# Kernel tuning notes

Hardware: AMD Instinct MI355X
Metric: run time of the kernel (lower is better)

## Reference

```python
import math
import jax, jax.numpy as jnp
from jax import lax

D_MODEL = 2048
BATCH = 4
SEQ = 2048
DEPTH = 2
DEC_BATCH = 128
DEC_SEQ = 8

MIX_WIDTH = D_MODEL
M_WIDTH = MIX_WIDTH // 2
M_HEADS = 4
M_DK = M_WIDTH // M_HEADS
M_DV = M_WIDTH // M_HEADS
S_WIDTH = MIX_WIDTH - M_WIDTH
S_HEADDIM = 64
S_HEADS = S_WIDTH // S_HEADDIM
S_GROUPS = 2
S_STATE = 128
S_CONV = 4
S_CONV_DIM = S_WIDTH + 2 * S_GROUPS * S_STATE
D_FF = ((8 * D_MODEL) // 3 + 127) // 128 * 128
FFN_CONV = 3
CHUNK = 64
ALPHA = (2 * DEPTH) ** 0.25
BETA = (8 * DEPTH) ** -0.25
LN_EPS = 1e-5
GN_EPS = 1e-6
SPLIT_SIZES = (M_WIDTH, M_WIDTH, M_WIDTH, M_WIDTH, M_HEADS, M_HEADS, S_WIDTH, S_CONV_DIM, S_HEADS)
IN_DIM = M_WIDTH * 4 + M_HEADS * 2 + S_WIDTH + S_CONV_DIM + S_HEADS


def split_columns(u, sizes):
    idx = []
    acc = 0
    for s in sizes[:-1]:
        acc += s
        idx.append(acc)
    return jnp.split(u, idx, axis=-1)


def layer_norm(x, g, b):
    xf = x.astype(jnp.float32)
    mu = jnp.mean(xf, axis=-1, keepdims=True)
    var = jnp.mean(jnp.square(xf - mu), axis=-1, keepdims=True)
    return ((xf - mu) * lax.rsqrt(var + LN_EPS) * g + b).astype(x.dtype)


def causal_dwconv(xp, w, bias):
    K = w.shape[0]
    T = xp.shape[1] - K + 1
    out = xp[:, 0:T] * w[0]
    for j in range(1, K):
        out = out + xp[:, j:j + T] * w[j]
    return out + bias


def chunk_len(T):
    return CHUNK if T % CHUNK == 0 else T


def to_chunks(a, L):
    B, T = a.shape[0], a.shape[1]
    return jnp.moveaxis(a.reshape((B, T // L, L) + a.shape[2:]), 1, 0)


def from_chunks(a):
    nc, B, L = a.shape[0], a.shape[1], a.shape[2]
    return jnp.moveaxis(a, 0, 1).reshape((B, nc * L) + a.shape[3:])


def mlstm_chunk(carry, inp):
    C, n, m = carry
    q, k, v, ig, lf = inp
    L = q.shape[1]
    causal = jnp.tril(jnp.ones((L, L), dtype=bool))[None, :, :, None]
    b = jnp.cumsum(lf, axis=1)
    log_w = jnp.where(causal, b[:, :, None, :] - b[:, None, :, :] + ig[:, None, :, :], -jnp.inf)
    log_inter = b + m[:, None, :]
    m_t = jnp.maximum(log_inter, jnp.max(log_w, axis=2))
    w_intra = jnp.exp(log_w - m_t[:, :, None, :])
    w_inter = jnp.exp(log_inter - m_t)
    s = jnp.einsum('bthd,bshd->btsh', q, k) * w_intra
    num = jnp.einsum('btsh,bshe->bthe', s, v) + w_inter[..., None] * jnp.einsum('bthd,bhde->bthe', q, C)
    den = jnp.sum(s, axis=2) + w_inter * jnp.einsum('bthd,bhd->bth', q, n)
    h = num / jnp.maximum(jnp.abs(den), jnp.exp(-m_t))[..., None]
    m_end = m_t[:, -1]
    w_end = jnp.exp(b[:, -1:, :] - b + ig - m_end[:, None, :])
    decay = jnp.exp(b[:, -1] + m - m_end)
    C_new = decay[..., None, None] * C + jnp.einsum('bsh,bshd,bshe->bhde', w_end, k, v)
    n_new = decay[..., None] * n + jnp.einsum('bsh,bshd->bhd', w_end, k)
    return (C_new, n_new, m_end), h


def mlstm_mixer(q, k, v, o_pre, i_pre, f_pre, b_i, b_f, norm_w, C0, n0, m0):
    f32 = jnp.float32
    B, T = q.shape[0], q.shape[1]
    q = q.reshape(B, T, M_HEADS, M_DK).astype(f32)
    k = k.reshape(B, T, M_HEADS, M_DK).astype(f32) * (M_DK ** -0.5)
    v = v.reshape(B, T, M_HEADS, M_DV).astype(f32)
    ig = (i_pre + b_i).astype(f32)
    lf = jax.nn.log_sigmoid((f_pre + b_f).astype(f32))
    L = chunk_len(T)
    xs = (to_chunks(q, L), to_chunks(k, L), to_chunks(v, L), to_chunks(ig, L), to_chunks(lf, L))
    (C, n, m), h = lax.scan(mlstm_chunk, (C0.astype(f32), n0.astype(f32), m0.astype(f32)), xs)
    h = from_chunks(h)
    mu = jnp.mean(h, axis=-1, keepdims=True)
    var = jnp.mean(jnp.square(h - mu), axis=-1, keepdims=True)
    hn = ((h - mu) * lax.rsqrt(var + GN_EPS)).reshape(B, T, M_WIDTH) * norm_w.astype(f32)
    out = hn * jax.nn.sigmoid(o_pre.astype(f32))
    return out, C, n, m


def ssd_chunk(S, inp):
    xs, dt, a, Bm, Cm = inp
    L = xs.shape[1]
    causal = jnp.tril(jnp.ones((L, L), dtype=bool))[None, :, :, None, None]
    b = jnp.cumsum(a, axis=1)
    decay = jnp.exp(jnp.where(causal, b[:, :, None] - b[:, None], -jnp.inf))
    cb = jnp.einsum('btgn,bsgn->btsg', Cm, Bm)
    mw = cb[..., None] * decay * dt[:, None]
    y = jnp.einsum('btsgh,bsghp->btghp', mw, xs) + jnp.exp(b)[..., None] * jnp.einsum('btgn,bghpn->btghp', Cm, S)
    w_end = jnp.exp(b[:, -1:] - b) * dt
    S_new = jnp.exp(b[:, -1])[..., None, None] * S + jnp.einsum('bsgh,bsgn,bsghp->bghpn', w_end, Bm, xs)
    return S_new, y


def ssd_mixer(z, xbc, dt_pre, conv_w, conv_b, dt_bias, A_log, D_skip, norm_w, S0, conv0):
    f32 = jnp.float32
    B, T = z.shape[0], z.shape[1]
    HG = S_HEADS // S_GROUPS
    xp = jnp.concatenate([conv0.astype(xbc.dtype), xbc], axis=1)
    conv_new = xp[:, -(S_CONV - 1):]
    xbc = jax.nn.silu(causal_dwconv(xp, conv_w, conv_b)).astype(f32)
    xs, Bm, Cm = jnp.split(xbc, [S_WIDTH, S_WIDTH + S_GROUPS * S_STATE], axis=-1)
    xs = xs.reshape(B, T, S_GROUPS, HG, S_HEADDIM)
    Bm = Bm.reshape(B, T, S_GROUPS, S_STATE)
    Cm = Cm.reshape(B, T, S_GROUPS, S_STATE)
    dt = jax.nn.softplus(dt_pre.astype(f32) + dt_bias.astype(f32)).reshape(B, T, S_GROUPS, HG)
    A = -jnp.exp(A_log.astype(f32)).reshape(S_GROUPS, HG)
    a = dt * A
    L = chunk_len(T)
    S0 = S0.astype(f32).reshape(B, S_GROUPS, HG, S_HEADDIM, S_STATE)
    inp = (to_chunks(xs, L), to_chunks(dt, L), to_chunks(a, L), to_chunks(Bm, L), to_chunks(Cm, L))
    S, y = lax.scan(ssd_chunk, S0, inp)
    y = from_chunks(y) + D_skip.astype(f32).reshape(S_GROUPS, HG)[..., None] * xs
    g = (y.reshape(B, T, S_WIDTH) * jax.nn.silu(z.astype(f32))).reshape(B, T, S_GROUPS, S_WIDTH // S_GROUPS)
    g = g * lax.rsqrt(jnp.mean(jnp.square(g), axis=-1, keepdims=True) + GN_EPS)
    out = g.reshape(B, T, S_WIDTH) * norm_w.astype(f32)
    return out, S.reshape(B, S_HEADS, S_HEADDIM, S_STATE), conv_new


def conv_ffn(x, w_up, conv_w, conv_b, w_down, buf):
    up = x @ w_up
    xp = jnp.concatenate([buf.astype(up.dtype), up], axis=1)
    buf_new = xp[:, -(FFN_CONV - 1):]
    c = causal_dwconv(xp, conv_w, conv_b)
    g, val = jnp.split(c, 2, axis=-1)
    return (jax.nn.silu(g) * val) @ w_down, buf_new


def layer(x, st, p):
    C0, n0, m0, S0, sconv0, fconv0 = st
    (w_in, b_i, b_f, m_norm_w, s_conv_w, s_conv_b, dt_bias, A_log, D_skip, s_norm_w, w_out,
     ln1_g, ln1_b, w_up, f_conv_w, f_conv_b, w_down, ln2_g, ln2_b) = p
    u = x @ w_in
    q, k, v, o_pre, i_pre, f_pre, z, xbc, dt_pre = split_columns(u, SPLIT_SIZES)
    h_m, C, n, m = mlstm_mixer(q, k, v, o_pre, i_pre, f_pre, b_i, b_f, m_norm_w, C0, n0, m0)
    h_s, S, sconv = ssd_mixer(z, xbc, dt_pre, s_conv_w, s_conv_b, dt_bias, A_log, D_skip, s_norm_w, S0, sconv0)
    mix = jnp.concatenate([h_m, h_s], axis=-1).astype(x.dtype) @ w_out
    x = layer_norm(ALPHA * x + mix, ln1_g, ln1_b)
    f, fconv = conv_ffn(x, w_up, f_conv_w, f_conv_b, w_down, fconv0)
    x = layer_norm(ALPHA * x + f, ln2_g, ln2_b)
    return x, (C, n, m, S, sconv, fconv)


def trunk(x, states, params):
    new = [[] for _ in states]
    for l in range(DEPTH):
        st_l = tuple(s[l] for s in states)
        p_l = tuple(w[l] for w in params)
        x, ns = layer(x, st_l, p_l)
        for j in range(len(ns)):
            new[j].append(ns[j])
    return x, tuple(jnp.stack(a, axis=0) for a in new)


def setup_inputs(seed: int = 0) -> dict:
    key = jax.random.key(seed)
    ks = iter(jax.random.split(key, 40))
    f32 = jnp.float32

    def nrm(shape, scale):
        return scale * jax.random.normal(next(ks), shape, f32)

    x_prompt = nrm((BATCH, SEQ, D_MODEL), 1.0)
    x_sample = nrm((DEC_BATCH, DEC_SEQ, D_MODEL), 1.0)
    state_mlstm_C = nrm((DEPTH, DEC_BATCH, M_HEADS, M_DK, M_DV), 0.5)
    state_mlstm_n = nrm((DEPTH, DEC_BATCH, M_HEADS, M_DK), 0.5)
    state_mlstm_m = nrm((DEPTH, DEC_BATCH, M_HEADS), 1.0)
    state_ssm = nrm((DEPTH, DEC_BATCH, S_HEADS, S_HEADDIM, S_STATE), 0.5)
    state_ssm_conv = nrm((DEPTH, DEC_BATCH, S_CONV - 1, S_CONV_DIM), 1.0)
    state_ffn_conv = nrm((DEPTH, DEC_BATCH, FFN_CONV - 1, 2 * D_FF), 1.0)
    w_in = nrm((DEPTH, D_MODEL, IN_DIM), D_MODEL ** -0.5)
    mlstm_b_i = nrm((DEPTH, M_HEADS), 0.1)
    mlstm_b_f = jnp.linspace(3.0, 6.0, M_HEADS, dtype=f32)[None, :] + nrm((DEPTH, M_HEADS), 0.1)
    mlstm_norm_w = 1.0 + nrm((DEPTH, M_WIDTH), 0.02)
    ssm_conv_w = nrm((DEPTH, S_CONV, S_CONV_DIM), S_CONV ** -0.5)
    ssm_conv_b = nrm((DEPTH, S_CONV_DIM), 0.02)
    dt0 = jnp.exp(jax.random.uniform(next(ks), (DEPTH, S_HEADS), f32, math.log(1e-3), math.log(1e-1)))
    ssm_dt_bias = dt0 + jnp.log(-jnp.expm1(-dt0))
    ssm_A_log = jnp.log(jax.random.uniform(next(ks), (DEPTH, S_HEADS), f32, 1.0, 16.0))
    ssm_D = 1.0 + nrm((DEPTH, S_HEADS), 0.1)
    ssm_norm_w = 1.0 + nrm((DEPTH, S_WIDTH), 0.02)
    w_out = nrm((DEPTH, MIX_WIDTH, D_MODEL), BETA * MIX_WIDTH ** -0.5)
    ln1_g = 1.0 + nrm((DEPTH, D_MODEL), 0.02)
    ln1_b = nrm((DEPTH, D_MODEL), 0.02)
    ffn_w_up = nrm((DEPTH, D_MODEL, 2 * D_FF), D_MODEL ** -0.5)
    ffn_conv_w = nrm((DEPTH, FFN_CONV, 2 * D_FF), FFN_CONV ** -0.5)
    ffn_conv_b = nrm((DEPTH, 2 * D_FF), 0.02)
    ffn_w_down = nrm((DEPTH, D_FF, D_MODEL), BETA * D_FF ** -0.5)
    ln2_g = 1.0 + nrm((DEPTH, D_MODEL), 0.02)
    ln2_b = nrm((DEPTH, D_MODEL), 0.02)
    return {'x_prompt': x_prompt, 'x_sample': x_sample,
            'state_mlstm_C': state_mlstm_C, 'state_mlstm_n': state_mlstm_n, 'state_mlstm_m': state_mlstm_m,
            'state_ssm': state_ssm, 'state_ssm_conv': state_ssm_conv, 'state_ffn_conv': state_ffn_conv,
            'w_in': w_in, 'mlstm_b_i': mlstm_b_i, 'mlstm_b_f': mlstm_b_f, 'mlstm_norm_w': mlstm_norm_w,
            'ssm_conv_w': ssm_conv_w, 'ssm_conv_b': ssm_conv_b, 'ssm_dt_bias': ssm_dt_bias,
# ... rest of the reference not shown
```

## Files before the change

kernel.hip:

```cpp
#include <hip/hip_runtime.h>
#include <hip/hip_cooperative_groups.h>
#include <cstdio>
namespace cg = cooperative_groups;

#ifndef MK_MULTI
#define MK_MULTI 0
#endif
#ifndef PROBE_REP
#define PROBE_REP -99
#endif
#ifndef PROBE_SYNCS
#define PROBE_SYNCS 0
#endif

#define DEV __device__ __forceinline__
#define LAS __attribute__((address_space(3)))
typedef unsigned short bf16_t;
typedef short bf16x8 __attribute__((ext_vector_type(8)));
typedef float f32x4 __attribute__((ext_vector_type(4)));
typedef float f32x2 __attribute__((ext_vector_type(2)));
typedef unsigned u32x4 __attribute__((ext_vector_type(4)));
typedef unsigned u32x2 __attribute__((ext_vector_type(2)));

constexpr int D = 2048, NPR = 8192, NSM = 1024, NTOK = 9216, INP = 6912, IN_DIM = 6680, DFF = 5504, DFF2 = 11008;
// ... 49 lines not shown
    const float* w_in; const float* b_i; const float* b_f; const float* m_norm_w; const float* s_conv_w; const float* s_conv_b; const float* dt_bias; const float* A_log; const float* D_skip;
    const float* s_norm_w; const float* w_out; const float* ln1_g; const float* ln1_b; const float* w_up; const float* f_conv_w; const float* f_conv_b; const float* w_down; const float* ln2_g; const float* ln2_b;
    float* out; unsigned char* ws; int ph_lo, ph_hi;
};

DEV float bf2f(bf16_t v) { return __uint_as_float(((unsigned)v) << 16); }
DEV bf16_t f2bf(float f) { unsigned u = __float_as_uint(f); u += 0x7FFFu + ((u >> 16) & 1u); return (bf16_t)(u >> 16); }
DEV unsigned pk2(float lo, float hi) { return (unsigned)f2bf(lo) | ((unsigned)f2bf(hi) << 16); }
DEV float bflo(unsigned w) { return __uint_as_float(w << 16); }
DEV float bfhi(unsigned w) { return __uint_as_float(w & 0xffff0000u); }
DEV float sigmoidf_(float x) { return __builtin_amdgcn_rcpf(1.0f + __expf(-x)); }
DEV float siluf_(float x) { return x * sigmoidf_(x); }
DEV float softplusf_(float x) { return fmaxf(x, 0.f) + log1pf(expf(-fabsf(x))); }
DEV float logsigf_(float x) { return fminf(x, 0.f) - log1pf(expf(-fabsf(x))); }
DEV float wave_sum(float v) {
#pragma unroll
    for (int o = 32; o >= 1; o >>= 1) v += __shfl_xor(v, o);
    return v; }
DEV float wave_max(float v) {
#pragma unroll
    for (int o = 32; o >= 1; o >>= 1) v = fmaxf(v, __shfl_xor(v, o));
    return v; }
DEV float wave_incl_sum(float v, int lane) {
#pragma unroll
    for (int o = 1; o < 64; o <<= 1) { float t = __shfl_up(v, o); if (lane >= o) v += t; }
    return v; }
DEV float wave_incl_max(float v, int lane) {
#pragma unroll
    for (int o = 1; o < 64; o <<= 1) { float t = __shfl_up(v, o); if (lane >= o) v = fmaxf(v, t); }
    return v; }
DEV f32x4 mfma16(bf16x8 a, bf16x8 b, f32x4 c) { return __builtin_amdgcn_mfma_f32_16x16x32_bf16(a, b, c, 0, 0, 0); }
DEV void unpack8(uint4 x, float (&f)[8]) { f[0] = bflo(x.x); f[1] = bfhi(x.x); f[2] = bflo(x.y); f[3] = bfhi(x.y); f[4] = bflo(x.z); f[5] = bfhi(x.z); f[6] = bflo(x.w); f[7] = bfhi(x.w); }

typedef short s16x4 __attribute__((ext_vector_type(4)));
DEV bf16x8 tr_frag(const bf16_t* T, int pitch, int krow0, int col0, int lane) {
    const int g = lane >> 4, q = (lane & 15) >> 2, pl = lane & 3;
    const bf16_t* a0 = T + (krow0 + 8 * g + q) * pitch + col0 + 4 * pl;
    const s16x4 lo = __builtin_amdgcn_ds_read_tr16_b64_v4i16((LAS s16x4*)a0);
    const s16x4 hi = __builtin_amdgcn_ds_read_tr16_b64_v4i16((LAS s16x4*)(a0 + 4 * pitch));
    return (bf16x8){lo[0], lo[1], lo[2], lo[3], hi[0], hi[1], hi[2], hi[3]};
}

namespace pg8 {
constexpr int BM = 256, BK = 64, HALF = 128, HTB = HALF * BK * 2, STAGE_BYTES = 8 * HTB, NXCD = 8, WGM = 8;
DEV int lds_byte(int r, int c) { const int st = (r >> 4) * 2 + (c >> 5), rr = r & 15, cc = c & 31, ob = rr * 64 + cc * 2; return st * 1024 + (ob ^ (((ob >> 9) & 1) << 5)); }
DEV void stage_rc(int b, int& R, int& C) { const int st = b / 1024, sb = b % 1024, swz = sb ^ (((sb >> 9) & 1) << 5); R = (st >> 1) * 16 + swz / 64; C = (st & 1) * 32 + (swz % 64) / 2; }
DEV int perm32(int rho) { const int n = rho >> 4, i = rho & 15; return 8 * (i >> 2) + 4 * n + (i & 3); }
struct Unit { int pm, pn, k0, nt, ks; };
struct Gemm { const bf16_t* A; const bf16_t* Bt; int M, N, K; };
struct StaticOrder {
    int nM, nN, nwg, G, c, ntk;
    DEV void init(int M, int N, int K, int G_, int c_) { nM = M / BM; nN = N / BM; nwg = nM * nN; G = G_; c = c_; ntk = K / BK; }
    DEV bool next(int i, Unit& u) const {
        const long L = (long)i * G + c; if (L >= nwg) return false;
        int wgid = (int)L; { const int q = nwg / NXCD, r = nwg % NXCD, xcd = wgid % NXCD, off = wgid / NXCD; wgid = (xcd < r ? xcd * (q + 1) : r * (q + 1) + (xcd - r) * q) + off; }
        const int nig = WGM * nN, gid = wgid / nig, fm = gid * WGM, gsz = (nM - fm) < WGM ? (nM - fm) : WGM;
        u.pm = fm + ((wgid % nig) % gsz); u.pn = (wgid % nig) / gsz; u.k0 = 0; u.nt = ntk; u.ks = -1; return true;
    }
};
struct TailSplitOrder {
    StaticOrder so; int c, ntk;
    DEV void init(int K, int c_) { so.init(NPR, D, K, 256, c_); c = c_; ntk = K / BK; }
    DEV bool next(int i, Unit& u) const {
        if (i == 0) return so.next(0, u);
        if (i > 1) return false;
        const int tt = c >> 3, ks = c & 7; u.pm = 32 + (tt >> 3); u.pn = tt & 7; u.ks = ks;
        const int pairs = ntk >> 1, base = pairs >> 3, rem = pairs & 7;
        const int p0 = ks * base + (ks < rem ? ks : rem), np = base + (ks < rem ? 1 : 0);
        u.k0 = p0 * 128; u.nt = np * 2; return true;
    }
};
DEV unsigned cvt_pk_bf16(float lo, float hi) { unsigned r; asm volatile("v_cvt_pk_bf16_f32 %0, %1, %2" : "=v"(r) : "v"(lo), "v"(hi)); return r; }
struct EpiF32 {
    static constexpr bool PERM = false;
    float* C; int ldc; float* part;
    DEV void operator()(const f32x4 (&acc)[2][2][4][2], const Unit& u, int wr, int wc, int fr, int fq) const {
        const int row0 = u.pm * BM + wr * 64 + fr, col0 = u.pn * BM + wc * 32 + 4 * fq;
        float* Cb = u.ks < 0 ? C : part + (size_t)u.ks * NSM * D - (size_t)NPR * ldc;
#pragma unroll
        for (int ai = 0; ai < 2; ++ai)
#pragma unroll
            for (int m = 0; m < 4; ++m) { float* rowp = Cb + (size_t)(row0 + ai * HALF + m * 16) * ldc + col0;
#pragma unroll
                for (int bj = 0; bj < 2; ++bj)
#pragma unroll
                    for (int n = 0; n < 2; ++n) *(f32x4*)(rowp + bj * HALF + n * 16) = acc[ai][bj][m][n]; }
    }
};
struct EpiBf16 {
    static constexpr bool PERM = true;
    bf16_t* O; int ldc;
    DEV void operator()(const f32x4 (&acc)[2][2][4][2], const Unit& u, int wr, int wc, int fr, int fq) const {
        const int row0 = u.pm * BM + wr * 64 + fr; const int col0 = u.pn * BM + wc * 32 + 8 * fq;
#pragma unroll
        for (int ai = 0; ai < 2; ++ai)
#pragma unroll
            for (int m = 0; m < 4; ++m) { bf16_t* rowp = O + (size_t)(row0 + ai * HALF + m * 16) * ldc + col0;
#pragma unroll
                for (int bj = 0; bj < 2; ++bj) { const f32x4 v0 = acc[ai][bj][m][0], v1 = acc[ai][bj][m][1];
                    u32x4 w; w.x = cvt_pk_bf16(v0[0], v0[1]); w.y = cvt_pk_bf16(v0[2], v0[3]); w.z = cvt_pk_bf16(v1[0], v1[1]); w.w = cvt_pk_bf16(v1[2], v1[3]);
                    *(u32x4*)(rowp + bj * HALF) = w; } }
    }
};

template <class Epi, class Sched>
DEV void gemm_phase(LAS unsigned char* lds, const Gemm g, const Sched& S, const Epi& E) {
    int tid_ = threadIdx.x; asm volatile("" : "+v"(tid_)); const int tid = tid_, wid = __builtin_amdgcn_readfirstlane(tid >> 6), lane = tid & 63, wr = wid >> 2, wc = wid & 3, fr = lane & 15, fq = lane >> 4;
    const int K = g.K;
    unsigned voffA[2], voffB[2];
#pragma unroll
    for (int i = 0; i < 2; ++i) { int R, C; stage_rc(tid * 16 + i * 8192, R, C); const int Rb = Epi::PERM ? ((R & ~31) + perm32(R & 31)) : R;
        voffA[i] = (unsigned)(R * K + C) * 2u; voffB[i] = (unsigned)(Rb * K + C) * 2u; }
    const size_t kstep = (size_t)(BK * 2);
    const size_t hstep = (size_t)HALF * K * 2;
    const size_t tstep = 2 * hstep;
    const unsigned ldsw = (unsigned)wid * 1024u;
    const int aoff = lds_byte(wr * 64 + fr, fq * 8), boff = lds_byte(wc * 32 + fr, fq * 8);
#define PG8_SA(b, h) (((b) * 2 + (h)) * HTB)
#define PG8_SB(b, h) ((4 + (b) * 2 + (h)) * HTB)
#define PG8_STAGE(bufoff, gbase, voff) do { _Pragma("unroll") for (int _i = 0; _i < 2; ++_i) \
        __builtin_amdgcn_global_load_lds((const unsigned*)((const char*)(gbase) + (voff)[_i]), (LAS unsigned*)(lds + (bufoff) + ldsw + _i * 8192), 16, 0, 0); } while (0)
#define PG8_LDA(dst, b, h) do { _Pragma("unroll") for (int m = 0; m < 4; ++m) _Pragma("unroll") for (int k = 0; k < 2; ++k) dst[m][k] = *(const LAS bf16x8*)(lds + PG8_SA(b, h) + aoff + m * 2048 + k * 1024); } while (0)
#define PG8_LDB(dst, b, h) do { _Pragma("unroll") for (int n = 0; n < 2; ++n) _Pragma("unroll") for (int k = 0; k < 2; ++k) dst[n][k] = *(const LAS bf16x8*)(lds + PG8_SB(b, h) + boff + n * 2048 + k * 1024); } while (0)
#define PG8_MMA(ai, bj, At, Bt) do { __builtin_amdgcn_s_setprio(1); _Pragma("unroll") for (int m = 0; m < 4; ++m) _Pragma("unroll") for (int n = 0; n < 2; ++n) _Pragma("unroll") for (int k = 0; k < 2; ++k) \
        acc[ai][bj][m][n] = __builtin_amdgcn_mfma_f32_16x16x32_bf16(Bt[n][k], At[m][k], acc[ai][bj][m][n], 0, 0, 0); __builtin_amdgcn_s_setprio(0); } while (0)
#define PG8_WAIT_V(n) asm volatile("s_waitcnt vmcnt(" #n ")" ::: "memory")
#define PG8_WAIT_L(n) asm volatile("s_waitcnt lgkmcnt(" #n ")" ::: "memory")
#define PG8_BAR __builtin_amdgcn_s_barrier()
#define PG8_SCHED __builtin_amdgcn_sched_barrier(0)
    Unit cur, nxt; int ui = 0;
    if (!S.next(0, cur)) return;
    f32x4 acc[2][2][4][2];
#pragma unroll
    for (int a = 0; a < 2; ++a)
#pragma unroll
        for (int b = 0; b < 2; ++b)
#pragma unroll
            for (int m = 0; m < 4; ++m)
#pragma unroll
                for (int n = 0; n < 2; ++n) acc[a][b][m][n] = (f32x4){0.f, 0.f, 0.f, 0.f};
    bf16x8 At[4][2], B0[2][2], B1[2][2];
    const char* cA = (const char*)g.A + (size_t)cur.pm * tstep + (size_t)cur.k0 * 2; const char* cB = (const char*)g.Bt + (size_t)cur.pn * tstep + (size_t)cur.k0 * 2;
    PG8_STAGE(PG8_SB(0, 0), cB, voffB); PG8_STAGE(PG8_SA(0, 0), cA, voffA); PG8_STAGE(PG8_SB(0, 1), cB + hstep, voffB); PG8_STAGE(PG8_SA(0, 1), cA + hstep, voffA);
    if (wr == 1) PG8_BAR;
    PG8_WAIT_V(4); PG8_BAR;
    PG8_STAGE(PG8_SB(1, 0), cB + kstep, voffB); PG8_STAGE(PG8_SA(1, 0), cA + kstep, voffA); PG8_STAGE(PG8_SB(1, 1), cB + hstep + kstep, voffB);
// ... 194 lines not shown
            u32x4 wv; wv.x = pk2(run[0], run[1]); wv.y = pk2(run[2], run[3]); wv.z = pk2(run[4], run[5]); wv.w = pk2(run[6], run[7]);
            *(u32x4*)(Cp + (size_t)c * 65536) = wv;
        }
    }
    {
        float* o = p.out + O_PC + (size_t)(l * 16 + bh) * 65536;
        const int e = (int)(e0 >> 8), d0 = (int)(e0 & 255);
#pragma unroll
        for (int i = 0; i < 8; ++i) o[(d0 + i) * 256 + e] = run[i];
    }
    if (slab == 0 && tid < 256) {
        float r = 0.f;
        const float* nl = (const float*)(p.ws + WS_NLOC) + (size_t)bh * 32 * 256 + tid;
        float* ns = (float*)(p.ws + WS_NST) + (size_t)bh * 32 * 256 + tid;
        for (int c = 0; c < 32; ++c) { r = fA[c] * r + fB[c] * nl[c * 256]; ns[c * 256] = r; }
        p.out[O_PN + (size_t)(l * 16 + bh) * 256 + tid] = r;
    }
    __syncthreads();
}

DEV void ssd_scan(const P& p, int l, int unit, unsigned char* lds) {
    int tid_ = threadIdx.x; asm volatile("" : "+v"(tid_)); const int bhd = unit >> 1, slab = unit & 1, tid = tid_;
    float* dec = (float*)lds;
    if (tid < 32) dec[tid] = expf(((const float*)(p.ws + WS_SBSUM))[bhd * 32 + tid]);
    __syncthreads();
    const size_t e0 = (size_t)slab * 4096 + tid * 8;
    float run[8];
#pragma unroll
    for (int i = 0; i < 8; ++i) run[i] = 0.f;
    const float* Sp = (const float*)(p.ws + WS_SBUF) + (size_t)bhd * 32 * 8192 + e0;
    bf16_t* Tp = (bf16_t*)(p.ws + WS_ST) + (size_t)bhd * 32 * 8192 + e0;
#pragma unroll 1
    for (int cb = 0; cb < 32; cb += 8) {
        f32x4 xx[8][2];
#pragma unroll
        for (int j = 0; j < 8; ++j) { xx[j][0] = __builtin_nontemporal_load((const f32x4*)(Sp + (size_t)(cb + j) * 8192)); xx[j][1] = __builtin_nontemporal_load((const f32x4*)(Sp + (size_t)(cb + j) * 8192 + 4)); }
#pragma unroll
        for (int j = 0; j < 8; ++j) {
            const int c = cb + j;
            const float a = dec[c];
#pragma unroll
            for (int i = 0; i < 4; ++i) { run[i] = a * run[i] + xx[j][0][i]; run[4 + i] = a * run[4 + i] + xx[j][1][i]; }
            u32x4 wv; wv.x = pk2(run[0], run[1]); wv.y = pk2(run[2], run[3]); wv.z = pk2(run[4], run[5]); wv.w = pk2(run[6], run[7]);
            *(u32x4*)(Tp + (size_t)c * 8192) = wv;
        }
    }
    float* o = p.out + O_PS + (size_t)(l * 64 + bhd) * 8192 + e0;
    *(f32x4*)o = (f32x4){run[0], run[1], run[2], run[3]}; *(f32x4*)(o + 4) = (f32x4){run[4], run[5], run[6], run[7]};
    __syncthreads();
}

DEV void convstate_copy(const P& p, int l, int unit) {
    const bf16_t* Ub = (const bf16_t*)(p.ws + WS_U);
    for (int i = threadIdx.x; i < 3 * 1536; i += NTHR) {
        const int j = i / 1536, ch = i % 1536;
        if (unit < 4) p.out[O_PSC + ((size_t)(l * 4 + unit) * 3 + j) * 1536 + ch] = bf2f(Ub[(size_t)(unit * 2048 + 2045 + j) * INP + UXS + ch]);
        else { const int b = unit - 4; p.out[O_SSC + ((size_t)(l * 128 + b) * 3 + j) * 1536 + ch] = bf2f(Ub[(size_t)(NPR + b * 8 + 5 + j) * INP + UXS + ch]); }
    }
}

DEV void mlstm_out(const P& p, int l, int unit, unsigned char* lds) {
    const int bh = unit >> 5, c = unit & 31, b = bh >> 2, h = bh & 3;
    int tid_ = threadIdx.x; asm volatile("" : "+v"(tid_)); const int tid = tid_, lane = tid & 63, w = tid >> 6, fr = lane & 15, fq = lane >> 4;
    const int r0 = b * 2048 + c * 64;
    const bf16_t* U = (const bf16_t*)(p.ws + WS_U) + (size_t)r0 * INP;
    bf16_t* Qs = (bf16_t*)lds;
    bf16_t* Ks = Qs + 64 * 264;
    bf16_t* V = Ks + 64 * 264;
    bf16_t* Ss = V + 64 * 272;
    float* fl = (float*)(lds + 113664);
    float* bsh = fl; float* ash = fl + 64; float* mth = fl + 128; float* wint = fl + 192; float* rdn = fl + 256; float* qn = fl + 320; float* nprev = fl + 384; float* red = fl + 640;
    float* stat = fl + 1152;
    if (w == 0) {
        const float ig = bf2f(U[(size_t)lane * INP + UIG + h]) + p.b_i[l * 4 + h];
        const float lf = logsigf_(bf2f(U[(size_t)lane * INP + UFG + h]) + p.b_f[l * 4 + h]);
        const float bs = wave_incl_sum(lf, lane);
        const float a = ig - bs;
        const float cm = wave_incl_max(a, lane);
        const float mprev = c > 0 ? ((const float*)(p.ws + WS_MST))[bh * 32 + c - 1] : 0.f;
        const float mt = bs + fmaxf(mprev, cm);
        bsh[lane] = bs; ash[lane] = a; mth[lane] = mt; wint[lane] = expf(bs + mprev - mt);
    }
    if (tid >= 256) { const int d = tid - 256; nprev[d] = c > 0 ? ((const float*)(p.ws + WS_NST))[(size_t)(bh * 32 + c - 1) * 256 + d] : 0.f; }
#pragma unroll
    for (int i = 0; i < 4; ++i) {
        const int it = tid + 512 * i, s_ = it >> 5, d8 = (it & 31) * 8;
        *(uint4*)(Qs + s_ * 264 + d8) = *(const uint4*)(U + (size_t)s_ * INP + UQ + h * 256 + d8);
        *(uint4*)(Ks + s_ * 264 + d8) = *(const uint4*)(U + (size_t)s_ * INP + UK + h * 256 + d8);
        *(uint4*)(V + s_ * 272 + d8) = *(const uint4*)(U + (size_t)s_ * INP + UV + h * 256 + d8);
    }
    __syncthreads();
    {
        const int mt_ = w >> 1, nt0 = (w & 1) * 2;
        f32x4 sacc[2] = {(f32x4){0.f, 0.f, 0.f, 0.f}, (f32x4){0.f, 0.f, 0.f, 0.f}};
#pragma unroll
        for (int k0 = 0; k0 < 256; k0 += 32) {
            const bf16x8 a = *(const bf16x8*)(Qs + (16 * mt_ + fr) * 264 + k0 + fq * 8);
#pragma unroll
            for (int n = 0; n < 2; ++n) { const bf16x8 bb = *(const bf16x8*)(Ks + (16 * (nt0 + n) + fr) * 264 + k0 + fq * 8); sacc[n] = mfma16(a, bb, sacc[n]); }
        }
#pragma unroll
        for (int n = 0; n < 2; ++n)
#pragma unroll
            for (int j = 0; j < 4; ++j) {
                const int t = 16 * mt_ + fq * 4 + j, s_ = 16 * (nt0 + n) + fr;
                const float val = (s_ <= t) ? sacc[n][j] * expf(bsh[t] - mth[t] + ash[s_]) : 0.f;
                Ss[t * 72 + s_] = f2bf(val);
// ... 490 lines not shown
            f32x4 o0 = s0 * dA, o1 = s1 * dA;
#pragma unroll
            for (int s = 0; s < 8; ++s) {
                const float xv = s < 4 ? xw0[s & 3] : xw1[s & 3];
                const f32x4 bm0 = *(const f32x4*)(Bmf + s * 128 + n0), bm1 = *(const f32x4*)(Bmf + s * 128 + n0 + 4);
                o0 += bm0 * xv; o1 += bm1 * xv;
            }
            __builtin_nontemporal_store(o0, (f32x4*)(So + pp * 128 + n0)); __builtin_nontemporal_store(o1, (f32x4*)(So + pp * 128 + n0 + 4));
        }
        asm volatile("" ::: "memory");
    }
    const float dsk = p.D_skip[l * 16 + head];
    float gts[4][4];
#pragma unroll
    for (int j = 0; j < 4; ++j) {
        const int t = (fq & 1) * 4 + j;
        const float eb = expf(bsh[w * 8 + t]);
        float ssq = 0.f;
#pragma unroll
        for (int nt = 0; nt < 4; ++nt) {
            const int hp = 64 * w + 16 * nt + fr;
            float y = eb * acc[nt][j] + dsk * xs[t * 512 + hp];
#pragma unroll
            for (int s = 0; s < 8; ++s) y += MW[(w * 8 + t) * 8 + s] * xs[s * 512 + hp];
            const float z = bf2f(U[(size_t)t * INP + UZ + g * 512 + hp]);
            const float gt = y * siluf_(z);
            gts[nt][j] = gt; ssq += gt * gt;
        }
        ssq += __shfl_xor(ssq, 1); ssq += __shfl_xor(ssq, 2); ssq += __shfl_xor(ssq, 4); ssq += __shfl_xor(ssq, 8);
        if (fr == 0 && fq < 2) red[t * 8 + w] = ssq;
    }
    __syncthreads();
    if (tid < 8) { float s = 0.f;
#pragma unroll
        for (int i = 0; i < 8; ++i) s += red[tid * 8 + i];
        stat[tid] = rsqrtf(s * (1.0f / 512.0f) + 1e-6f); }
    __syncthreads();
    if (fq < 2) {
        bf16_t* MX = (bf16_t*)(p.ws + WS_MIXIN);
#pragma unroll
        for (int j = 0; j < 4; ++j) {
            const int t = fq * 4 + j;
#pragma unroll
            for (int nt = 0; nt < 4; ++nt) {
                const int ch = g * 512 + 64 * w + 16 * nt + fr;
                MX[(size_t)(r0 + t) * D + 1024 + ch] = f2bf(gts[nt][j] * stat[t] * p.s_norm_w[l * 1024 + ch]);
            }
        }
    }
    __syncthreads();
}

DEV void phase_ln(const P& p, int l, int which) {
    const int lane = threadIdx.x & 63, w = threadIdx.x >> 6;
    const float* gam = (which ? p.ln2_g : p.ln1_g) + l * D; const float* bet = (which ? p.ln2_b : p.ln1_b) + l * D;
    const float* mix = (const float*)(p.ws + WS_MIXF);
    float* xf = (float*)(p.ws + WS_XF); bf16_t* xb = (bf16_t*)(p.ws + WS_XB);
    const bool first = (l == 0 && which == 0), lastp = (l == 1 && which == 1), split = (gridDim.x == 256);
    for (int r = blockIdx.x * 8 + w; r < NTOK; r += gridDim.x * 8) {
        const float* src = first ? (r < NPR ? p.x_prompt + (size_t)r * D : p.x_sample + (size_t)(r - NPR) * D) : xf + (size_t)r * D;
        float* dst = lastp ? p.out + (size_t)r * D : xf + (size_t)r * D;
        f32x4 y[8]; float s = 0.f;
#pragma unroll
        for (int i = 0; i < 8; ++i) { const int cidx = i * 256 + lane * 4;
            f32x4 mv;
            if (split && r >= NPR) { const float* pp = (const float*)(p.ws + WS_PART) + (size_t)(r - NPR) * D + cidx; mv = *(const f32x4*)pp;
#pragma unroll
                for (int k = 1; k < 8; ++k) mv += *(const f32x4*)(pp + (size_t)k * NSM * D); }
            else mv = *(const f32x4*)(mix + (size_t)r * D + cidx);
            y[i] = *(const f32x4*)(src + cidx) * ALPHA + mv; s += (y[i][0] + y[i][1]) + (y[i][2] + y[i][3]); }
        const float mu = wave_sum(s) * (1.0f / D);
        float q = 0.f;
#pragma unroll
        for (int i = 0; i < 8; ++i) { y[i] = y[i] - mu; q += (y[i][0] * y[i][0] + y[i][1] * y[i][1]) + (y[i][2] * y[i][2] + y[i][3] * y[i][3]); }
        const float rs = rsqrtf(wave_sum(q) * (1.0f / D) + 1e-5f);
#pragma unroll
        for (int i = 0; i < 8; ++i) { const int cidx = i * 256 + lane * 4;
            const f32x4 o = y[i] * rs * *(const f32x4*)(gam + cidx) + *(const f32x4*)(bet + cidx);
            *(f32x4*)(dst + cidx) = o;
            u32x2 wv; wv.x = pk2(o[0], o[1]); wv.y = pk2(o[2], o[3]);
            *(u32x2*)(xb + (size_t)r * D + cidx) = wv; }
    }
}

DEV void phase_ffn_gate(const P& p, int l) {
    const bf16_t* up = (const bf16_t*)(p.ws + WS_UP); bf16_t* act = (bf16_t*)(p.ws + WS_ACT);
    const float* fw = p.f_conv_w + (size_t)l * 3 * DFF2; const float* fb = p.f_conv_b + (size_t)l * DFF2;
    const int total = (NTOK / 8) * (DFF / 8);
    for (int it = blockIdx.x * NTHR + threadIdx.x; it < total; it += gridDim.x * NTHR) {
        const int rb = it / (DFF / 8), j8 = (it % (DFF / 8)) * 8, r0 = rb * 8;
        const bool smp = r0 >= NPR; const int t0 = smp ? 0 : (r0 & 2047); const int sb = (r0 - NPR) >> 3;
        float wg[3][8], wv[3][8], bg[8], bv[8];
#pragma unroll
        for (int k = 0; k < 3; ++k) {
            const f32x4 a0 = *(const f32x4*)(fw + k * DFF2 + j8), a1 = *(const f32x4*)(fw + k * DFF2 + j8 + 4), c0 = *(const f32x4*)(fw + k * DFF2 + DFF + j8), c1 = *(const f32x4*)(fw + k * DFF2 + DFF + j8 + 4);
#pragma unroll
            for (int i = 0; i < 4; ++i) { wg[k][i] = a0[i]; wg[k][4 + i] = a1[i]; wv[k][i] = c0[i]; wv[k][4 + i] = c1[i]; }
        }
        { const f32x4 a0 = *(const f32x4*)(fb + j8), a1 = *(const f32x4*)(fb + j8 + 4), c0 = *(const f32x4*)(fb + DFF + j8), c1 = *(const f32x4*)(fb + DFF + j8 + 4);
#pragma unroll
          for (int i = 0; i < 4; ++i) { bg[i] = a0[i]; bg[4 + i] = a1[i]; bv[i] = c0[i]; bv[4 + i] = c1[i]; } }
        float g0[8], g1[8], v0[8], v1[8];
        if (t0 > 0) {
            unpack8(*(const uint4*)(up + (size_t)(r0 - 2) * DFF2 + j8), g0); unpack8(*(const uint4*)(up + (size_t)(r0 - 2) * DFF2 + DFF + j8), v0);
            unpack8(*(const uint4*)(up + (size_t)(r0 - 1) * DFF2 + j8), g1); unpack8(*(const uint4*)(up + (size_t)(r0 - 1) * DFF2 + DFF + j8), v1);
        } else if (smp) {
            const float* bp = p.st_fconv + (size_t)(l * 128 + sb) * 2 * DFF2;
            const f32x4 a0 = *(const f32x4*)(bp + j8), a1 = *(const f32x4*)(bp + j8 + 4), c0 = *(const f32x4*)(bp + DFF + j8), c1 = *(const f32x4*)(bp + DFF + j8 + 4);
            const f32x4 d0 = *(const f32x4*)(bp + DFF2 + j8), d1 = *(const f32x4*)(bp + DFF2 + j8 + 4), e0 = *(const f32x4*)(bp + DFF2 + DFF + j8), e1 = *(const f32x4*)(bp + DFF2 + DFF + j8 + 4);
#pragma unroll
            for (int i = 0; i < 4; ++i) { g0[i] = a0[i]; g0[4 + i] = a1[i]; v0[i] = c0[i]; v0[4 + i] = c1[i]; g1[i] = d0[i]; g1[4 + i] = d1[i]; v1[i] = e0[i]; v1[4 + i] = e1[i]; }
        } else {
#pragma unroll
            for (int i = 0; i < 8; ++i) { g0[i] = 0.f; g1[i] = 0.f; v0[i] = 0.f; v1[i] = 0.f; }
        }
#pragma unroll
        for (int rr = 0; rr < 8; ++rr) {
            float g2[8], v2[8];
            unpack8(*(const uint4*)(up + (size_t)(r0 + rr) * DFF2 + j8), g2); unpack8(*(const uint4*)(up + (size_t)(r0 + rr) * DFF2 + DFF + j8), v2);
            float o[8];
#pragma unroll
            for (int i = 0; i < 8; ++i) {
                const float ag = bg[i] + wg[0][i] * g0[i] + wg[1][i] * g1[i] + wg[2][i] * g2[i];
                const float av = bv[i] + wv[0][i] * v0[i] + wv[1][i] * v1[i] + wv[2][i] * v2[i];
                o[i] = ag * __builtin_amdgcn_rcpf(1.0f + __expf(-ag)) * av;
                g0[i] = g1[i]; g1[i] = g2[i]; v0[i] = v1[i]; v1[i] = v2[i];
            }
            u32x4 wv4; wv4.x = pk2(o[0], o[1]); wv4.y = pk2(o[2], o[3]); wv4.z = pk2(o[4], o[5]); wv4.w = pk2(o[6], o[7]);
            *(u32x4*)(act + (size_t)(r0 + rr) * DFF + j8) = wv4;
        }
    }
    const int tot2 = 132 * 2 * (DFF2 / 8);
    for (int it = blockIdx.x * NTHR + threadIdx.x; it < tot2; it += gridDim.x * NTHR) {
        const int c8 = (it % (DFF2 / 8)) * 8, rr = it / (DFF2 / 8), j = rr & 1, sq = rr >> 1;
        float* o; size_t row;
        if (sq < 4) { o = p.out + O_PFC + ((size_t)(l * 4 + sq) * 2 + j) * DFF2 + c8; row = (size_t)sq * 2048 + 2046 + j; }
        else { const int b = sq - 4; o = p.out + O_SFC + ((size_t)(l * 128 + b) * 2 + j) * DFF2 + c8; row = (size_t)NPR + b * 8 + 6 + j; }
        float xf[8]; unpack8(*(const uint4*)(up + row * DFF2 + c8), xf);
        *(f32x4*)o = (f32x4){xf[0], xf[1], xf[2], xf[3]}; *(f32x4*)(o + 4) = (f32x4){xf[4], xf[5], xf[6], xf[7]};
    }
}


#define XB_TMO      128
#define XB_XCNT(j)  (256  + 64 * (j))
#define XB_XSUB(j)  (1280 + 64 * (j))
#define XB_XGEN(j)  (2304 + 64 * (j))
#define XB_TOP      3328
#define XB_TOPGEN   3392
#define XCD_BAR_WORDS 3456
#define XB_SPIN_CAP (1u << 20)
DEV unsigned xb_ld(unsigned* p)              { return __hip_atomic_load(p, __ATOMIC_RELAXED, __HIP_MEMORY_SCOPE_AGENT); }
DEV unsigned xb_add(unsigned* p, unsigned v) { return __hip_atomic_fetch_add(p, v, __ATOMIC_RELAXED, __HIP_MEMORY_SCOPE_AGENT); }
DEV unsigned xb_xcc_id() { return (unsigned)__builtin_amdgcn_s_getreg((3 << 11) | 20) & 0xFu; }
#define XB_SPIN(cond, bar) do { unsigned _sp = 0; while (cond) { __builtin_amdgcn_s_sleep(1); \
    if ((++_sp & 255u) == 0u) { if (xb_ld(&(bar)[XB_TMO])) break; if (_sp > XB_SPIN_CAP) { atomicAdd(&(bar)[XB_TMO], 1u); break; } } } } while (0)
struct XcdBarrier { unsigned* bar; unsigned x; volatile LAS unsigned* st; };
DEV XcdBarrier xcd_barrier_post(unsigned* bar, volatile LAS unsigned* st) {
    XcdBarrier b; b.bar = bar; b.x = xb_xcc_id(); b.st = st;
    if (threadIdx.x == 0) (void)xb_add(&bar[XB_XCNT(b.x)], 1u);
    return b;
}
DEV void xcd_barrier_complete(unsigned* bar, unsigned x, unsigned& nloc, unsigned& nx) {
    const unsigned G = gridDim.x * gridDim.y * gridDim.z;
    unsigned sum, cnt, mine, sp = 0u;
    for (;;) {
        sum = 0u; cnt = 0u; mine = 0u;
#pragma unroll
        for (unsigned j = 0; j < 16; ++j) { const unsigned c = xb_ld(&bar[XB_XCNT(j)]); sum += c; cnt += (c > 0u) ? 1u : 0u; mine = (j == x) ? c : mine; }
        if (sum == G) break;
        __builtin_amdgcn_s_sleep(1);
        if ((++sp & 255u) == 0u) { if (xb_ld(&bar[XB_TMO])) break; if (sp > XB_SPIN_CAP) { atomicAdd(&bar[XB_TMO], 1u); break; } }
    }
    nloc = mine > 0u ? mine : 1u; nx = cnt > 0u ? cnt : 1u;
}
DEV void xcd_barrier(const XcdBarrier& b) {
    asm volatile("s_waitcnt vmcnt(0)" ::: "memory");
    __syncthreads();
    if (threadIdx.x == 0) {
        unsigned* bar = b.bar;
        __builtin_amdgcn_s_waitcnt(0);
        unsigned nloc = b.st[0], nx = b.st[1];
        if (nloc == 0u) { xcd_barrier_complete(bar, b.x, nloc, nx); b.st[0] = nloc; b.st[1] = nx; }
        const unsigned old = xb_add(&bar[XB_XSUB(b.x)], 1u);
        const unsigned gen = old / nloc;
        if (old + 1u == (gen + 1u) * nloc) {
            __builtin_amdgcn_fence(__ATOMIC_RELEASE, "agent");
            asm volatile("s_waitcnt vmcnt(0)" ::: "memory");
            const unsigned og = xb_add(&bar[XB_TOP], 1u);
            const unsigned tg = og / nx;
            if (og + 1u == (tg + 1u) * nx) xb_add(&bar[XB_TOPGEN], 1u);
            else XB_SPIN(xb_ld(&bar[XB_TOPGEN]) == tg, bar);
            __builtin_amdgcn_fence(__ATOMIC_ACQUIRE, "agent");
            xb_add(&bar[XB_XGEN(b.x)], 1u);
            asm volatile("s_waitcnt vmcnt(0)" ::: "memory");
        } else {
            XB_SPIN(xb_ld(&bar[XB_XGEN(b.x)]) == gen, bar);
            __builtin_amdgcn_fence(__ATOMIC_ACQUIRE, "agent");
            asm volatile("s_waitcnt vmcnt(0)" ::: "memory");
        }
    }
    __syncthreads();
}

constexpr int NPHASE = 21;
DEV void run_phase(const P& p, int l, int q, unsigned char* lds) {
    int bid = blockIdx.x, G = gridDim.x; asm volatile("" : "+s"(bid), "+s"(G));
    if (q == 0) {
        pg8::Gemm g{(const bf16_t*)(p.ws + WS_XB), (const bf16_t*)(p.ws + WS_WIN) + (size_t)l * INP * D, NTOK, INP, D};
        pg8::StaticOrder S; S.init(NTOK, INP, D, G, bid);
        pg8::EpiBf16 E{(bf16_t*)(p.ws + WS_U), INP};
        pg8::gemm_phase<pg8::EpiBf16, pg8::StaticOrder>((LAS unsigned char*)lds, g, S, E);
    } else if (q == 1) {
        const int par = bid & 1;
#pragma unroll 1
        for (int half = 0; half < 2; ++half) {
            if ((half ^ par) == 0) {
                for (int u = bid; u < 512; u += G) smp_mlstm(p, l, u, lds);
                for (int u = bid; u < 256; u += G) smp_ssd(p, l, u, lds);
            } else {
                for (int u = bid; u < 512; u += G) mlstm_local(p, l, u, lds);
                for (int u = bid; u < 256; u += G) ssd_local(p, l, u, lds);
            }
        }
    } else if (q == 2) {
        for (int u = bid; u < 256; u += G) mlstm_scan(p, l, u, lds);
        for (int u = bid; u < 128; u += G) ssd_scan(p, l, u, lds);
        for (int u = bid; u < 132; u += G) convstate_copy(p, l, u);
    } else if (q == 3) {
        for (int u = bid; u < 512; u += G) mlstm_out(p, l, u, lds);
        for (int u = bid; u < 256; u += G) ssd_out(p, l, u, lds);
    } else if (q == 4) {
        pg8::Gemm g{(const bf16_t*)(p.ws + WS_MIXIN), (const bf16_t*)(p.ws + WS_WOUT) + (size_t)l * D * D, NTOK, D, D};
        pg8::EpiF32 E{(float*)(p.ws + WS_MIXF), D, (float*)(p.ws + WS_PART)};
        if (G == 256) { pg8::TailSplitOrder S; S.init(D, bid); pg8::gemm_phase<pg8::EpiF32, pg8::TailSplitOrder>((LAS unsigned char*)lds, g, S, E); }
        else { pg8::StaticOrder S; S.init(NTOK, D, D, G, bid); pg8::gemm_phase<pg8::EpiF32, pg8::StaticOrder>((LAS unsigned char*)lds, g, S, E); }
    } else if (q == 5) {
        phase_ln(p, l, 0);
    } else if (q == 6) {
        pg8::Gemm g{(const bf16_t*)(p.ws + WS_XB), (const bf16_t*)(p.ws + WS_WUP) + (size_t)l * DFF2 * D, NTOK, DFF2, D};
        pg8::StaticOrder S; S.init(NTOK, DFF2, D, G, bid);
        pg8::EpiBf16 E{(bf16_t*)(p.ws + WS_UP), DFF2};
        pg8::gemm_phase<pg8::EpiBf16, pg8::StaticOrder>((LAS unsigned char*)lds, g, S, E);
    } else if (q == 7) {
        phase_ffn_gate(p, l);
    } else if (q == 8) {
        pg8::Gemm g{(const bf16_t*)(p.ws + WS_ACT), (const bf16_t*)(p.ws + WS_WDN) + (size_t)l * D * DFF, NTOK, D, DFF};
        pg8::EpiF32 E{(float*)(p.ws + WS_MIXF), D, (float*)(p.ws + WS_PART)};
        if (G == 256) { pg8::TailSplitOrder S; S.init(DFF, bid); pg8::gemm_phase<pg8::EpiF32, pg8::TailSplitOrder>((LAS unsigned char*)lds, g, S, E); }
        else { pg8::StaticOrder S; S.init(NTOK, D, DFF, G, bid); pg8::gemm_phase<pg8::EpiF32, pg8::StaticOrder>((LAS unsigned char*)lds, g, S, E); }
    } else {
        phase_ln(p, l, 1);
    }
}
#if MK_MULTI
template <int T> __global__ void __launch_bounds__(NTHR, 2) k_unit(P p) {
    extern __shared__ __attribute__((aligned(16))) unsigned char lds[];
    const int l = p.ph_lo; int bid = blockIdx.x, G = gridDim.x;
    if (T == 11) for (int u = bid; u < 512; u += G) smp_mlstm(p, l, u, lds);
    if (T == 12) for (int u = bid; u < 256; u += G) smp_ssd(p, l, u, lds);
    if (T == 13) for (int u = bid; u < 512; u += G) mlstm_local(p, l, u, lds);
    if (T == 14) for (int u = bid; u < 256; u += G) ssd_local(p, l, u, lds);
    if (T == 31) for (int u = bid; u < 512; u += G) mlstm_out(p, l, u, lds);
    if (T == 32) for (int u = bid; u < 256; u += G) ssd_out(p, l, u, lds);
    if (T == 21) for (int u = bid; u < 256; u += G) mlstm_scan(p, l, u, lds);
    if (T == 22) for (int u = bid; u < 128; u += G) ssd_scan(p, l, u, lds);
}
template <int Q> __global__ void __launch_bounds__(NTHR, 2) k_phase(P p) {
    extern __shared__ __attribute__((aligned(16))) unsigned char lds[];
    if (Q < 0) phase_prologue(p, lds); else run_phase(p, p.ph_lo, Q, lds);
}
#else
__global__ void __launch_bounds__(NTHR, 2) mk_fwd(P p) {
    extern __shared__ __attribute__((aligned(16))) unsigned char lds[];
    cg::grid_group grid = cg::this_grid();
    if (p.ph_hi < 0) grid.sync();
    if (threadIdx.x < 4) ((unsigned*)(lds + LDS_BYTES - 16))[threadIdx.x] = 0u;
    __syncthreads();
    (void)xcd_barrier_post((unsigned*)(p.ws + WS_BAR), (volatile LAS unsigned*)(lds + LDS_BYTES - 16));
#define GSYNC() do { XcdBarrier b_; b_.bar = (unsigned*)(p.ws + WS_BAR); b_.x = xb_xcc_id(); b_.st = (volatile LAS unsigned*)(lds + LDS_BYTES - 16); xcd_barrier(b_); } while (0)
    phase_prologue(p, lds);
#pragma unroll 1
    for (int l = 0; l < 2; ++l) {
        GSYNC(); run_phase(p, l, 0, lds);
        GSYNC(); run_phase(p, l, 1, lds);
        GSYNC(); run_phase(p, l, 2, lds);
        GSYNC(); run_phase(p, l, 3, lds);
        GSYNC(); run_phase(p, l, 4, lds);
        GSYNC(); run_phase(p, l, 5, lds);
        GSYNC(); run_phase(p, l, 6, lds);
        GSYNC(); run_phase(p, l, 7, lds);
        GSYNC(); run_phase(p, l, 8, lds);
        GSYNC(); run_phase(p, l, 9, lds);
    }
    for (int i = 0; i < PROBE_SYNCS; ++i) GSYNC();
}
#endif

extern "C" void kernel_launch(void* const* d_in, const int* in_sizes, int n_in, void* d_out, int out_size, void* d_ws, size_t ws_size, hipStream_t stream) {
    static int grid = 0;
    if (grid == 0) {
        if (n_in != 27 || ws_size < WS_END) { fprintf(stderr, "kernel_launch: unexpected n_in %d or ws_size %zu (need %zu)\n", n_in, ws_size, (size_t)WS_END); grid = -1; return; }
        int dev = 0, cus = 0, per_cu = 0;
// ... 49 lines not shown
```

Measured before the change: 3.158 ms.

## Store GEMM mixer outputs and residual stream in bf16 instead of fp32

The W_out and FFN-down GEMMs now write bf16 through the bf16 epilogue, with the split-K tail partials still kept in fp32. LayerNorm reads the residual from the bf16 copy and no longer keeps an fp32 residual buffer. This halves the traffic for the mixer outputs and for reading and writing the residual. The cost is bf16 rounding on the residual stream and on the GEMM outputs between layers, which may reduce accuracy. Small tweaks to the thread index and unit initialisation are also included.

Result: faster. 3.093 ms (-2.1%).

```diff
diff --git a/kernel.hip b/kernel.hip
--- a/kernel.hip
+++ b/kernel.hip
@@ -125,6 +125,7 @@
     int nM, nN, nwg, G, c, ntk;
     DEV void init(int M, int N, int K, int G_, int c_) { nM = M / BM; nN = N / BM; nwg = nM * nN; G = G_; c = c_; ntk = K / BK; }
     DEV bool next(int i, Unit& u) const {
+        u.pm = 0; u.pn = 0; u.k0 = 0; u.nt = 4; u.ks = -1;
         const long L = (long)i * G + c; if (L >= nwg) return false;
         int wgid = (int)L; { const int q = nwg / NXCD, r = nwg % NXCD, xcd = wgid % NXCD, off = wgid / NXCD; wgid = (xcd < r ? xcd * (q + 1) : r * (q + 1) + (xcd - r) * q) + off; }
         const int nig = WGM * nN, gid = wgid / nig, fm = gid * WGM, gsz = (nM - fm) < WGM ? (nM - fm) : WGM;
@@ -135,6 +136,7 @@
     StaticOrder so; int c, ntk;
     DEV void init(int K, int c_) { so.init(NPR, D, K, 256, c_); c = c_; ntk = K / BK; }
     DEV bool next(int i, Unit& u) const {
+        u.pm = 0; u.pn = 0; u.k0 = 0; u.nt = 4; u.ks = -1;
         if (i == 0) return so.next(0, u);
         if (i > 1) return false;
         const int tt = c >> 3, ks = c & 7; u.pm = 32 + (tt >> 3); u.pn = tt & 7; u.ks = ks;
@@ -162,9 +164,19 @@
 };
 struct EpiBf16 {
     static constexpr bool PERM = true;
-    bf16_t* O; int ldc;
+    bf16_t* O; int ldc; float* part;
     DEV void operator()(const f32x4 (&acc)[2][2][4][2], const Unit& u, int wr, int wc, int fr, int fq) const {
         const int row0 = u.pm * BM + wr * 64 + fr; const int col0 = u.pn * BM + wc * 32 + 8 * fq;
+        if (u.ks >= 0) {
+            float* pb = part + (size_t)u.ks * NSM * ldc + (size_t)(row0 - NPR) * ldc + col0;
+#pragma unroll
+            for (int ai = 0; ai < 2; ++ai)
+#pragma unroll
+                for (int m = 0; m < 4; ++m)
+#pragma unroll
+                    for (int bj = 0; bj < 2; ++bj) { float* q = pb + (size_t)(ai * HALF + m * 16) * ldc + bj * HALF; *(f32x4*)q = acc[ai][bj][m][0]; *(f32x4*)(q + 4) = acc[ai][bj][m][1]; }
+            return;
+        }
 #pragma unroll
         for (int ai = 0; ai < 2; ++ai)
 #pragma unroll
@@ -465,7 +477,8 @@
 
 DEV void convstate_copy(const P& p, int l, int unit) {
     const bf16_t* Ub = (const bf16_t*)(p.ws + WS_U);
-    for (int i = threadIdx.x; i < 3 * 1536; i += NTHR) {
+    int tid_ = threadIdx.x; asm volatile("" : "+v"(tid_));
+    for (int i = tid_; i < 3 * 1536; i += NTHR) {
         const int j = i / 1536, ch = i % 1536;
         if (unit < 4) p.out[O_PSC + ((size_t)(l * 4 + unit) * 3 + j) * 1536 + ch] = bf2f(Ub[(size_t)(unit * 2048 + 2045 + j) * INP + UXS + ch]);
         else { const int b = unit - 4; p.out[O_SSC + ((size_t)(l * 128 + b) * 3 + j) * 1536 + ch] = bf2f(Ub[(size_t)(NPR + b * 8 + 5 + j) * INP + UXS + ch]); }
@@ -1062,23 +1075,24 @@
 }
 
 DEV void phase_ln(const P& p, int l, int which) {
-    const int lane = threadIdx.x & 63, w = threadIdx.x >> 6;
+    int tid_ = threadIdx.x; asm volatile("" : "+v"(tid_));
+    const int lane = tid_ & 63, w = tid_ >> 6;
     const float* gam = (which ? p.ln2_g : p.ln1_g) + l * D; const float* bet = (which ? p.ln2_b : p.ln1_b) + l * D;
-    const float* mix = (const float*)(p.ws + WS_MIXF);
-    float* xf = (float*)(p.ws + WS_XF); bf16_t* xb = (bf16_t*)(p.ws + WS_XB);
+    const bf16_t* mix = (const bf16_t*)(p.ws + WS_MIXF);
+    bf16_t* xb = (bf16_t*)(p.ws + WS_XB);
     const bool first = (l == 0 && which == 0), lastp = (l == 1 && which == 1), split = (gridDim.x == 256);
     for (int r = blockIdx.x * 8 + w; r < NTOK; r += gridDim.x * 8) {
-        const float* src = first ? (r < NPR ? p.x_prompt + (size_t)r * D : p.x_sample + (size_t)(r - NPR) * D) : xf + (size_t)r * D;
-        float* dst = lastp ? p.out + (size_t)r * D : xf + (size_t)r * D;
         f32x4 y[8]; float s = 0.f;
 #pragma unroll
         for (int i = 0; i < 8; ++i) { const int cidx = i * 256 + lane * 4;
-            f32x4 mv;
+            f32x4 xv, mv;
+            if (first) xv = *(const f32x4*)((r < NPR ? p.x_prompt + (size_t)r * D : p.x_sample + (size_t)(r - NPR) * D) + cidx);
+            else { const uint2 t = *(const uint2*)(xb + (size_t)r * D + cidx); xv = (f32x4){bflo(t.x), bfhi(t.x), bflo(t.y), bfhi(t.y)}; }
             if (split && r >= NPR) { const float* pp = (const float*)(p.ws + WS_PART) + (size_t)(r - NPR) * D + cidx; mv = *(const f32x4*)pp;
 #pragma unroll
                 for (int k = 1; k < 8; ++k) mv += *(const f32x4*)(pp + (size_t)k * NSM * D); }
-            else mv = *(const f32x4*)(mix + (size_t)r * D + cidx);
-            y[i] = *(const f32x4*)(src + cidx) * ALPHA + mv; s += (y[i][0] + y[i][1]) + (y[i][2] + y[i][3]); }
+            else { const uint2 t = *(const uint2*)(mix + (size_t)r * D + cidx); mv = (f32x4){bflo(t.x), bfhi(t.x), bflo(t.y), bfhi(t.y)}; }
+            y[i] = xv * ALPHA + mv; s += (y[i][0] + y[i][1]) + (y[i][2] + y[i][3]); }
         const float mu = wave_sum(s) * (1.0f / D);
         float q = 0.f;
 #pragma unroll
@@ -1087,9 +1101,8 @@
 #pragma unroll
         for (int i = 0; i < 8; ++i) { const int cidx = i * 256 + lane * 4;
             const f32x4 o = y[i] * rs * *(const f32x4*)(gam + cidx) + *(const f32x4*)(bet + cidx);
-            *(f32x4*)(dst + cidx) = o;
-            u32x2 wv; wv.x = pk2(o[0], o[1]); wv.y = pk2(o[2], o[3]);
-            *(u32x2*)(xb + (size_t)r * D + cidx) = wv; }
+            if (lastp) *(f32x4*)(p.out + (size_t)r * D + cidx) = o;
+            else { u32x2 wv; wv.x = pk2(o[0], o[1]); wv.y = pk2(o[2], o[3]); *(u32x2*)(xb + (size_t)r * D + cidx) = wv; } }
     }
 }
 
@@ -1097,7 +1110,8 @@
     const bf16_t* up = (const bf16_t*)(p.ws + WS_UP); bf16_t* act = (bf16_t*)(p.ws + WS_ACT);
     const float* fw = p.f_conv_w + (size_t)l * 3 * DFF2; const float* fb = p.f_conv_b + (size_t)l * DFF2;
     const int total = (NTOK / 8) * (DFF / 8);
-    for (int it = blockIdx.x * NTHR + threadIdx.x; it < total; it += gridDim.x * NTHR) {
+    int tid_ = threadIdx.x; asm volatile("" : "+v"(tid_));
+    for (int it = blockIdx.x * NTHR + tid_; it < total; it += gridDim.x * NTHR) {
         const int rb = it / (DFF / 8), j8 = (it % (DFF / 8)) * 8, r0 = rb * 8;
         const bool smp = r0 >= NPR; const int t0 = smp ? 0 : (r0 & 2047); const int sb = (r0 - NPR) >> 3;
         float wg[3][8], wv[3][8], bg[8], bv[8];
@@ -1141,7 +1155,7 @@
         }
     }
     const int tot2 = 132 * 2 * (DFF2 / 8);
-    for (int it = blockIdx.x * NTHR + threadIdx.x; it < tot2; it += gridDim.x * NTHR) {
+    for (int it = blockIdx.x * NTHR + tid_; it < tot2; it += gridDim.x * NTHR) {
         const int c8 = (it % (DFF2 / 8)) * 8, rr = it / (DFF2 / 8), j = rr & 1, sq = rr >> 1;
         float* o; size_t row;
         if (sq < 4) { o = p.out + O_PFC + ((size_t)(l * 4 + sq) * 2 + j) * DFF2 + c8; row = (size_t)sq * 2048 + 2046 + j; }
@@ -1219,7 +1233,7 @@
     if (q == 0) {
         pg8::Gemm g{(const bf16_t*)(p.ws + WS_XB), (const bf16_t*)(p.ws + WS_WIN) + (size_t)l * INP * D, NTOK, INP, D};
         pg8::StaticOrder S; S.init(NTOK, INP, D, G, bid);
-        pg8::EpiBf16 E{(bf16_t*)(p.ws + WS_U), INP};
+        pg8::EpiBf16 E{(bf16_t*)(p.ws + WS_U), INP, nullptr};
         pg8::gemm_phase<pg8::EpiBf16, pg8::StaticOrder>((LAS unsigned char*)lds, g, S, E);
     } else if (q == 1) {
         const int par = bid & 1;
@@ -1242,23 +1256,23 @@
         for (int u = bid; u < 256; u += G) ssd_out(p, l, u, lds);
     } else if (q == 4) {
         pg8::Gemm g{(const bf16_t*)(p.ws + WS_MIXIN), (const bf16_t*)(p.ws + WS_WOUT) + (size_t)l * D * D, NTOK, D, D};
-        pg8::EpiF32 E{(float*)(p.ws + WS_MIXF), D, (float*)(p.ws + WS_PART)};
-        if (G == 256) { pg8::TailSplitOrder S; S.init(D, bid); pg8::gemm_phase<pg8::EpiF32, pg8::TailSplitOrder>((LAS unsigned char*)lds, g, S, E); }
-        else { pg8::StaticOrder S; S.init(NTOK, D, D, G, bid); pg8::gemm_phase<pg8::EpiF32, pg8::StaticOrder>((LAS unsigned char*)lds, g, S, E); }
+        pg8::EpiBf16 E{(bf16_t*)(p.ws + WS_MIXF), D, (float*)(p.ws + WS_PART)};
+        if (G == 256) { pg8::TailSplitOrder S; S.init(D, bid); pg8::gemm_phase<pg8::EpiBf16, pg8::TailSplitOrder>((LAS unsigned char*)lds, g, S, E); }
+        else { pg8::StaticOrder S; S.init(NTOK, D, D, G, bid); pg8::gemm_phase<pg8::EpiBf16, pg8::StaticOrder>((LAS unsigned char*)lds, g, S, E); }
     } else if (q == 5) {
         phase_ln(p, l, 0);
     } else if (q == 6) {
         pg8::Gemm g{(const bf16_t*)(p.ws + WS_XB), (const bf16_t*)(p.ws + WS_WUP) + (size_t)l * DFF2 * D, NTOK, DFF2, D};
         pg8::StaticOrder S; S.init(NTOK, DFF2, D, G, bid);
-        pg8::EpiBf16 E{(bf16_t*)(p.ws + WS_UP), DFF2};
+        pg8::EpiBf16 E{(bf16_t*)(p.ws + WS_UP), DFF2, nullptr};
         pg8::gemm_phase<pg8::EpiBf16, pg8::StaticOrder>((LAS unsigned char*)lds, g, S, E);
     } else if (q == 7) {
         phase_ffn_gate(p, l);
     } else if (q == 8) {
         pg8::Gemm g{(const bf16_t*)(p.ws + WS_ACT), (const bf16_t*)(p.ws + WS_WDN) + (size_t)l * D * DFF, NTOK, D, DFF};
-        pg8::EpiF32 E{(float*)(p.ws + WS_MIXF), D, (float*)(p.ws + WS_PART)};
-        if (G == 256) { pg8::TailSplitOrder S; S.init(DFF, bid); pg8::gemm_phase<pg8::EpiF32, pg8::TailSplitOrder>((LAS unsigned char*)lds, g, S, E); }
-        else { pg8::StaticOrder S; S.init(NTOK, D, DFF, G, bid); pg8::gemm_phase<pg8::EpiF32, pg8::StaticOrder>((LAS unsigned char*)lds, g, S, E); }
+        pg8::EpiBf16 E{(bf16_t*)(p.ws + WS_MIXF), D, (float*)(p.ws + WS_PART)};
+        if (G == 256) { pg8::TailSplitOrder S; S.init(DFF, bid); pg8::gemm_phase<pg8::EpiBf16, pg8::TailSplitOrder>((LAS unsigned char*)lds, g, S, E); }
+        else { pg8::StaticOrder S; S.init(NTOK, D, DFF, G, bid); pg8::gemm_phase<pg8::EpiBf16, pg8::StaticOrder>((LAS unsigned char*)lds, g, S, E); }
     } else {
         phase_ln(p, l, 1);
     }
```
